# Optimization experiments

Hardware: AMD Instinct MI355X
Metric: run time of the kernel (lower is better)

Reference implementation:

```python
import math
import jax
import jax.numpy as jnp
from jax import lax

D_MODEL = 1024
BATCH = 8
SEQ = 2048
DEPTH = 2

GRID_W = 64
CTX_LEN = 256
N_MIXERS = 2
N_MLA = (DEPTH + 1) // 2
N_HYENA = DEPTH // 2

MLA_HEADS = 16
QK_NOPE = 64
QK_ROPE = 32
QK_DIM = QK_NOPE + QK_ROPE
V_HEAD = 64
Q_LORA = 512
KV_LORA = 256
ROPE_THETA = 10000.0
Q_BLOCK = 128

HY_BANDS = 16
HY_POS_DIM = 1 + 2 * HY_BANDS
HY_FILTER_HIDDEN = 64
HY_DECAY_SLOW = math.log(100.0) / 1.5
HY_DECAY_FAST = math.log(100.0) / 0.3
HY_FILTER_INIT = 0.02

D_FF = 2816

EPS = 1e-6
F32 = jnp.float32


def rmsnorm(x, g):
    xf = x.astype(F32)
    y = xf * lax.rsqrt(jnp.mean(xf * xf, axis=-1, keepdims=True) + EPS)
    return (y * g.astype(F32)).astype(x.dtype)


def modulate(h, shift, scale):
    return h * (1 + scale) + shift


def dwconv3(x, w, b):
    xp = jnp.pad(x, ((0, 0), (1, 1), (0, 0)))
    return xp[:, :-2] * w[0] + xp[:, 1:-1] * w[1] + xp[:, 2:] * w[2] + b


def axial_rope_tables(rows):
    row = jnp.repeat(jnp.arange(rows, dtype=F32), GRID_W)
    col = jnp.tile(jnp.arange(GRID_W, dtype=F32), rows)
    half = QK_ROPE // 2
    inv_freq = ROPE_THETA ** (-jnp.arange(0, half, 2, dtype=F32) / half)
    ang_r = row[:, None] * inv_freq
    ang_c = col[:, None] * inv_freq
    ang = jnp.concatenate([ang_r, ang_r, ang_c, ang_c], axis=-1)
    return jnp.cos(ang), jnp.sin(ang)


def apply_axial_rope(x, cos, sin):
    q = QK_ROPE // 4
    xf = x.astype(F32)
    rot = jnp.concatenate([-xf[..., q:2 * q], xf[..., :q], -xf[..., 3 * q:], xf[..., 2 * q:3 * q]], axis=-1)
    return (xf * cos + rot * sin).astype(x.dtype)


def mla_queries(h, w_dq, g_q, w_uq, cos, sin):
    B, L, _ = h.shape
    cq = rmsnorm(h @ w_dq, g_q)
    q = (cq @ w_uq).reshape(B, L, MLA_HEADS, QK_DIM)
    q_nope, q_pe = q[..., :QK_NOPE], q[..., QK_NOPE:]
    if cos is not None:
        q_pe = apply_axial_rope(q_pe, cos[None, :, None, :], sin[None, :, None, :])
    return jnp.concatenate([q_nope, q_pe], axis=-1)


def mla_keys_values(h, w_dkv, g_kv, w_uk, w_uv, cos, sin):
    B, L, _ = h.shape
    kv = h @ w_dkv
    ckv = rmsnorm(kv[..., :KV_LORA], g_kv)
    k_pe = kv[..., KV_LORA:]
    if cos is not None:
        k_pe = apply_axial_rope(k_pe, cos[None], sin[None])
    k_nope = (ckv @ w_uk).reshape(B, L, MLA_HEADS, QK_NOPE)
    v = (ckv @ w_uv).reshape(B, L, MLA_HEADS, V_HEAD)
    k_pe = jnp.broadcast_to(k_pe[:, :, None, :], (B, L, MLA_HEADS, QK_ROPE))
    return jnp.concatenate([k_nope, k_pe], axis=-1), v


def block_attention(q, k, v):
    B, Lq, H, dk = q.shape
    nblk = Lq // Q_BLOCK
    scale = 1.0 / math.sqrt(dk)
    qb = q.reshape(B, nblk, Q_BLOCK, H, dk).transpose(1, 0, 2, 3, 4)

    def one_block(qblk):
        s = jnp.einsum('bqhd,bkhd->bhqk', qblk, k).astype(F32) * scale
        p = jax.nn.softmax(s, axis=-1).astype(v.dtype)
        return jnp.einsum('bhqk,bkhd->bqhd', p, v)

    o = lax.map(one_block, qb)
    return o.transpose(1, 0, 2, 3, 4).reshape(B, Lq, H * v.shape[-1])


def hyena_pos_features(L):
    t = jnp.linspace(0.0, 1.0, L, dtype=F32)
    w = 2.0 * math.pi * jnp.arange(L, dtype=F32) / L
    f = jnp.linspace(1e-4, HY_BANDS - 1, HY_BANDS, dtype=F32)
    z = jnp.concatenate([t[:, None], jnp.cos(w[:, None] * f), -jnp.sin(w[:, None] * f)], axis=-1)
    return t, z


def hyena_filters(L, f_w1, f_b1, f_freq1, f_w2, f_b2, f_freq2, f_w3, decay):
    t, z = hyena_pos_features(L)
    h = jnp.sin(f_freq1.astype(F32) * (z @ f_w1.astype(F32) + f_b1.astype(F32)))
    h = jnp.sin(f_freq2.astype(F32) * (h @ f_w2.astype(F32) + f_b2.astype(F32)))
    h = h @ f_w3.astype(F32)
    window = jnp.exp(-t[:, None] * jnp.abs(decay.astype(F32))[None, :])
    d = h.shape[1] // 2
    return h[:, :d] * window, h[:, d:] * window


def two_sided_fftconv(u, h_fwd, h_bwd):
    L = u.shape[1]
    filt = jnp.concatenate([h_fwd, jnp.zeros((1, h_fwd.shape[1]), F32), h_bwd[1:][::-1]], axis=0)
    filt_f = jnp.fft.rfft(filt, n=2 * L, axis=0)
    u_f = jnp.fft.rfft(u.astype(F32), n=2 * L, axis=1)
    y = jnp.fft.irfft(u_f * filt_f[None], n=2 * L, axis=1)[:, :L]
    return y.astype(u.dtype)


def hyena_mixer(u, w_in, b_in, conv_w, conv_b, f_w1, f_b1, f_freq1, f_w2, f_b2, f_freq2, f_w3, decay, d_bias, w_out, b_out):
    L = u.shape[1]
    z = dwconv3(u @ w_in + b_in, conv_w, conv_b)
    x1, x2, v = jnp.split(z, 3, axis=-1)
    h_fwd, h_bwd = hyena_filters(L, f_w1, f_b1, f_freq1, f_w2, f_b2, f_freq2, f_w3, decay)
    v = v * x2
    y = (two_sided_fftconv(v, h_fwd, h_bwd) + v * d_bias) * x1
    return y @ w_out + b_out


def conv_ffn(h, w_up, conv_w, conv_b, w_down):
    z = dwconv3(h @ w_up, conv_w, conv_b)
    a, g = jnp.split(z, 2, axis=-1)
    return (jax.nn.silu(g) * a) @ w_down


def setup_inputs(seed: int = 0) -> dict:
    key = jax.random.key(seed)
    ks = jax.random.split(key, 40)
    D = D_MODEL

    def nrm(i, shape, scale):
        return jax.random.normal(ks[i], shape, F32) * scale

    def gain(i, shape):
        return 1.0 + nrm(i, shape, 0.05)

    decay_base = jnp.linspace(HY_DECAY_SLOW, HY_DECAY_FAST, D, dtype=F32)
    return {
        'x': nrm(0, (BATCH, SEQ, D), 1.0),
        'c': nrm(1, (BATCH, D), 1.0),
        'ctx': nrm(2, (BATCH, CTX_LEN, D), 1.0),
        'c_ctx': nrm(3, (D,), 1.0),
        'mod_w': nrm(4, (DEPTH, D, 6 * D), D ** -0.5),
        'mod_b': nrm(5, (DEPTH, 6 * D), 0.02),
        'norm_mix_g': gain(6, (DEPTH, D)),
        'norm_ffn_g': gain(7, (DEPTH, D)),
        'mla_w_dq': nrm(8, (N_MLA, D, Q_LORA), D ** -0.5),
        'mla_g_q': gain(9, (N_MLA, Q_LORA)),
        'mla_w_uq': nrm(10, (N_MLA, Q_LORA, MLA_HEADS * QK_DIM), Q_LORA ** -0.5),
        'mla_w_dkv': nrm(11, (N_MLA, D, KV_LORA + QK_ROPE), D ** -0.5),
        'mla_g_kv': gain(12, (N_MLA, KV_LORA)),
        'mla_w_uk': nrm(13, (N_MLA, KV_LORA, MLA_HEADS * QK_NOPE), KV_LORA ** -0.5),
        'mla_w_uv': nrm(14, (N_MLA, KV_LORA, MLA_HEADS * V_HEAD), KV_LORA ** -0.5),
        'mla_w_o': nrm(15, (N_MLA, MLA_HEADS * V_HEAD, D), (MLA_HEADS * V_HEAD) ** -0.5),
        'hy_w_in': nrm(16, (N_HYENA, D, 3 * D), D ** -0.5),
        'hy_b_in': nrm(17, (N_HYENA, 3 * D), 0.02),
        'hy_conv_w': nrm(18, (N_HYENA, 3, 3 * D), 3 ** -0.5),
        'hy_conv_b': nrm(19, (N_HYENA, 3 * D), 0.02),
        'hy_f_w1': nrm(20, (N_HYENA, HY_POS_DIM, HY_FILTER_HIDDEN), HY_POS_DIM ** -0.5),
        'hy_f_b1': nrm(21, (N_HYENA, HY_FILTER_HIDDEN), 0.1),
        'hy_f_freq1': gain(22, (N_HYENA, HY_FILTER_HIDDEN)),
        'hy_f_w2': nrm(23, (N_HYENA, HY_FILTER_HIDDEN, HY_FILTER_HIDDEN), HY_FILTER_HIDDEN ** -0.5),
        'hy_f_b2': nrm(24, (N_HYENA, HY_FILTER_HIDDEN), 0.1),
        'hy_f_freq2': gain(25, (N_HYENA, HY_FILTER_HIDDEN)),
        'hy_f_w3': nrm(26, (N_HYENA, HY_FILTER_HIDDEN, 2 * D), HY_FILTER_INIT),
        'hy_decay': decay_base[None, :] * (1.0 + nrm(27, (N_HYENA, D), 0.05)),
        'hy_d_bias': nrm(28, (N_HYENA, D), 1.0),
        'hy_w_out': nrm(29, (N_HYENA, D, D), D ** -0.5),
        'hy_b_out': nrm(30, (N_HYENA, D), 0.02),
        'ffn_w_up': nrm(31, (DEPTH, D, 2 * D_FF), D ** -0.5),
        'ffn_conv_w': nrm(32, (DEPTH, 3, 2 * D_FF), 3 ** -0.5),
        'ffn_conv_b': nrm(33, (DEPTH, 2 * D_FF), 0.02),
        'ffn_w_down': nrm(34, (DEPTH, D_FF, D), D_FF ** -0.5),
        'final_g': gain(35, (D,)),
    }


def reference(x, c, ctx, c_ctx, mod_w, mod_b, norm_mix_g, norm_ffn_g,
              mla_w_dq, mla_g_q, mla_w_uq, mla_w_dkv, mla_g_kv, mla_w_uk, mla_w_uv, mla_w_o,
              hy_w_in, hy_b_in, hy_conv_w, hy_conv_b, hy_f_w1, hy_f_b1, hy_f_freq1, hy_f_w2, hy_f_b2,
              hy_f_freq2, hy_f_w3, hy_decay, hy_d_bias, hy_w_out, hy_b_out,
              ffn_w_up, ffn_conv_w, ffn_conv_b, ffn_w_down, final_g):
    L = x.shape[1]
    ROWS = L // GRID_W
    cos, sin = axial_rope_tables(ROWS)
    silu_c = jax.nn.silu(c)
    silu_cc = jax.nn.silu(c_ctx)
    h_ctx = ctx
    for i in range(DEPTH):
        last = i == DEPTH - 1
        j = i // N_MIXERS
        mod_x = silu_c @ mod_w[i] + mod_b[i]
        mod_c = silu_cc @ mod_w[i] + mod_b[i]
        sh1, sc1, g1, sh2, sc2, g2 = [m[:, None, :] for m in jnp.split(mod_x, 6, axis=-1)]
        csh1, csc1, cg1, csh2, csc2, cg2 = jnp.split(mod_c, 6, axis=-1)
        hx = modulate(rmsnorm(x, norm_mix_g[i]), sh1, sc1)
        if i % N_MIXERS == 0:
            hc = modulate(rmsnorm(h_ctx, norm_mix_g[i]), csh1, csc1)
            qx = mla_queries(hx, mla_w_dq[j], mla_g_q[j], mla_w_uq[j], cos, sin)
            kx, vx = mla_keys_values(hx, mla_w_dkv[j], mla_g_kv[j], mla_w_uk[j], mla_w_uv[j], cos, sin)
            kc, vc = mla_keys_values(hc, mla_w_dkv[j], mla_g_kv[j], mla_w_uk[j], mla_w_uv[j], None, None)
            ox = block_attention(qx, jnp.concatenate([kc, kx], axis=1), jnp.concatenate([vc, vx], axis=1))
            x = x + g1 * (ox @ mla_w_o[j])
            if not last:
                qc = mla_queries(hc, mla_w_dq[j], mla_g_q[j], mla_w_uq[j], None, None)
                oc = block_attention(qc, kc, vc)
                h_ctx = h_ctx + cg1 * (oc @ mla_w_o[j])
        else:
            hy = (hy_w_in[j], hy_b_in[j], hy_conv_w[j], hy_conv_b[j], hy_f_w1[j], hy_f_b1[j], hy_f_freq1[j],
                  hy_f_w2[j], hy_f_b2[j], hy_f_freq2[j], hy_f_w3[j], hy_decay[j], hy_d_bias[j],
                  hy_w_out[j], hy_b_out[j])
            x = x + g1 * hyena_mixer(hx, *hy)
            if not last:
                hc = modulate(rmsnorm(h_ctx, norm_mix_g[i]), csh1, csc1)
                h_ctx = h_ctx + cg1 * hyena_mixer(hc, *hy)
        ffn = (ffn_w_up[i], ffn_conv_w[i], ffn_conv_b[i], ffn_w_down[i])
        x = x + g2 * conv_ffn(modulate(rmsnorm(x, norm_ffn_g[i]), sh2, sc2), *ffn)
        if not last:
            h_ctx = h_ctx + cg2 * conv_ffn(modulate(rmsnorm(h_ctx, norm_ffn_g[i]), csh2, csc2), *ffn)
    return rmsnorm(x, final_g)
```

## Files before the change

kernel.hip:

```cpp
#include <hip/hip_runtime.h>
#include <hip/hip_cooperative_groups.h>
#include <cstdio>
namespace cg = cooperative_groups;

typedef unsigned short bf16_t;
typedef short bf16x8 __attribute__((ext_vector_type(8)));
typedef float f32x4 __attribute__((ext_vector_type(4)));
typedef float f32x16 __attribute__((ext_vector_type(16)));

#define LDS_BYTES 163840
#define HALF_LDS 81920
#define NPHASE 19

struct P {
  const float *x, *c, *ctx, *c_ctx, *mod_w, *mod_b, *norm_mix_g, *norm_ffn_g;
  const float *w_dq, *g_q, *w_uq, *w_dkv, *g_kv, *w_uk, *w_uv, *w_o;
  const float *hy_w_in, *hy_b_in, *hy_conv_w, *hy_conv_b, *f_w1, *f_b1, *f_freq1, *f_w2, *f_b2, *f_freq2, *f_w3, *hy_decay, *hy_d_bias, *hy_w_out, *hy_b_out;
  const float *ffn_w_up, *ffn_conv_w, *ffn_conv_b, *ffn_w_down, *final_g;
  float* X;
  bf16_t *wt_dq, *wt_dkv, *wt_uq, *wt_uk, *wt_uv, *wt_o, *wt_hin, *wt_hout, *wt_up0, *wt_up1, *wt_dn0, *wt_dn1;
  float *modv, *rq, *rkv, *modp;
  unsigned* bar;
  bf16_t *wt_f3, *h2bf, *X16;
  bf16_t *Rf, *kpe, *hxc, *cq, *kv, *Q, *Kn, *Vt, *act, *x1h, *vvT, *Yp;
// ... 46 lines not shown
#pragma unroll
        for (unsigned j = 0; j < 16; ++j) { const unsigned c = xb_ld(&bar[XB_XCNT(j)]); sum += c; cnt += (c > 0u) ? 1u : 0u; mine = (j == x) ? c : mine; }
        if (sum == G) break;
        __builtin_amdgcn_s_sleep(1);
        if ((++sp & 255u) == 0u) { if (xb_ld(&bar[XB_TMO])) break; if (sp > XB_SPIN_CAP) { atomicAdd(&bar[XB_TMO], 1u); break; } }
    }
    nloc = mine > 0u ? mine : 1u; nx = cnt > 0u ? cnt : 1u;
}
__device__ __forceinline__ void xcd_barrier(const XcdBarrier& b) {
    asm volatile("s_waitcnt vmcnt(0)" ::: "memory");
    __syncthreads();
    if (threadIdx.x == 0) {
        unsigned* bar = b.bar;
        __builtin_amdgcn_s_waitcnt(0);
        unsigned nloc = b.st[0], nx = b.st[1];
        if (nloc == 0u) { xcd_barrier_complete(bar, b.x, nloc, nx); b.st[0] = nloc; b.st[1] = nx; }
        const unsigned old = xb_add(&bar[XB_XSUB(b.x)], 1u);
        const unsigned gen = old / nloc;
        if (old + 1u == (gen + 1u) * nloc) {
            __builtin_amdgcn_fence(__ATOMIC_RELEASE, "agent");
            asm volatile("s_waitcnt vmcnt(0)" ::: "memory");
            const unsigned og = xb_add(&bar[XB_TOP], 1u);
            const unsigned tg = og / nx;
            if (og + 1u == (tg + 1u) * nx) xb_add(&bar[XB_TOPGEN], 1u);
            else XB_SPIN(xb_ld(&bar[XB_TOPGEN]) == tg, bar);
            __builtin_amdgcn_fence(__ATOMIC_ACQUIRE, "agent");
            xb_add(&bar[XB_XGEN(b.x)], 1u);
            asm volatile("s_waitcnt vmcnt(0)" ::: "memory");
        } else {
            XB_SPIN(xb_ld(&bar[XB_XGEN(b.x)]) == gen, bar);
            __builtin_amdgcn_fence(__ATOMIC_ACQUIRE, "agent");
            asm volatile("s_waitcnt vmcnt(0)" ::: "memory");
        }
    }
    __syncthreads();
}

__device__ __forceinline__ void prep_weight_tile(CP& p, char* smem, int wt) {
  const int tid = get_tid();
  int id = 0;
  {
    const int cnt[13] = {64, 40, 96, 32, 32, 128, 384, 128, 704, 704, 352, 352, 32};
#pragma unroll
    for (int i = 0; i < 12; ++i) { if (id == i && wt >= cnt[i]) { wt -= cnt[i]; id = i + 1; } }
  }
  const float* src; int K, N; bf16_t* dst; const float* scale = nullptr; int perm = 0;
  switch (id) {
    case 0: src = p.w_dq; K = 1024; N = 512; dst = p.wt_dq; break;
    case 1: src = p.w_dkv; K = 1024; N = 288; dst = p.wt_dkv; break;
    case 2: src = p.w_uq; K = 512; N = 1536; dst = p.wt_uq; scale = p.g_q; break;
    case 3: src = p.w_uk; K = 256; N = 1024; dst = p.wt_uk; scale = p.g_kv; break;
    case 4: src = p.w_uv; K = 256; N = 1024; dst = p.wt_uv; scale = p.g_kv; break;
    case 5: src = p.w_o; K = 1024; N = 1024; dst = p.wt_o; break;
    case 6: src = p.hy_w_in; K = 1024; N = 3072; dst = p.wt_hin; perm = 2; break;
    case 7: src = p.hy_w_out; K = 1024; N = 1024; dst = p.wt_hout; break;
    case 8: src = p.ffn_w_up; K = 1024; N = 5632; dst = p.wt_up0; perm = 1; break;
    case 9: src = p.ffn_w_up + (size_t)1024 * 5632; K = 1024; N = 5632; dst = p.wt_up1; perm = 1; break;
    case 10: src = p.ffn_w_down; K = 2816; N = 1024; dst = p.wt_dn0; break;
    case 11: src = p.ffn_w_down + (size_t)2816 * 1024; K = 2816; N = 1024; dst = p.wt_dn1; break;
    default: src = p.f_w3; K = 64; N = 2048; dst = p.wt_f3; break;
  }
  const int ntn = (N + 63) >> 6;
  const int kt = wt / ntn, nt = wt - kt * ntn;
  const int k0 = kt * 128, n0 = nt * 64;
  int np0;
  if (perm == 1) { const int half = n0 / 2816, f = n0 - half * 2816; np0 = (f >> 6) * 128 + half * 64; }
  else if (perm == 2) { if (n0 < 1024) np0 = n0; else { const int m = n0 - 1024, half = m >> 10, f = m & 1023; np0 = 1024 + (f >> 6) * 128 + half * 64; } }
  else np0 = n0;
  bf16_t* t16 = (bf16_t*)smem;
  f32x4 v[8];
#pragma unroll
  for (int i = 0; i < 8; ++i) {
    const int idx = tid + 256 * i; const int kr = idx >> 4, c4 = idx & 15;
    v[i] = (f32x4){0.f, 0.f, 0.f, 0.f};
    if (n0 + 4 * c4 < N && k0 + kr < K) v[i] = *(const f32x4*)(src + (size_t)(k0 + kr) * N + n0 + 4 * c4);
  }
#pragma unroll
  for (int i = 0; i < 8; ++i) {
    const int idx = tid + 256 * i; const int kr = idx >> 4, c4 = idx & 15;
    const float sc = (scale && k0 + kr < K) ? scale[k0 + kr] : 1.f;
#pragma unroll
    for (int j = 0; j < 4; ++j) t16[(4 * c4 + j) * 136 + kr] = f2bf(v[i][j] * sc);
  }
  __syncthreads();
#pragma unroll
  for (int i = 0; i < 4; ++i) {
    const int idx = tid + 256 * i; const int n = idx >> 4, ch = idx & 15;
    if (n0 + n < N && k0 + ch * 8 < K) *(uint4*)(dst + (size_t)(np0 + n) * K + k0 + ch * 8) = *(const uint4*)(t16 + n * 136 + ch * 8);
  }
  __syncthreads();
}

__device__ __forceinline__ void prep_modvec(CP& p, char* smem, int it) {
  const int tid = get_tid();
  const int layer = it / 384, rem = it - layer * 384, cb = rem >> 2, ks = rem & 3;
  float* s_lds = (float*)smem;
  float* red = (float*)(smem + 12288);
  const int kbase = ks * 256;
  for (int idx = tid; idx < 9 * 256; idx += 256) {
    const int r = idx >> 8, k = idx & 255;
    const float v = r < 8 ? p.c[r * 1024 + kbase + k] : p.c_ctx[kbase + k];
    s_lds[k * 12 + r] = v / (1.f + __expf(-v));
  }
  __syncthreads();
  const int col = cb * 64 + (tid & 63), kg = tid >> 6;
  const float* W = p.mod_w + (size_t)layer * 1024 * 6144 + (size_t)kbase * 6144 + col;
  float acc[9];
// ... 212 lines not shown
      for (int q = 0; q < NP; ++q) t += part[(size_t)q * pstride + row];
      s = rsqrtf(t * inv_n + 1e-6f);
    }
    uint2 u; u.x = pack2(v[0] * s, v[1] * s); u.y = pack2(v[2] * s, v[3] * s);
    *(uint2*)(out + row * ld + col) = u;
  }
};
struct EpiDown {
  static constexpr int KIND = 0; static constexpr bool ROWSUM = true;
  bf16_t* out; int ld; int ostride; float* part; int nslots; bf16_t* kpe; int ropecol;
  __device__ __forceinline__ float c4(int g, int rig, int col, f32x4 v) const {
    const size_t row = (size_t)g * ostride + rig;
    if (kpe && col >= ropecol) {
      const int i0 = col - ropecol;
      f32x4 o = v;
      const float p0 = __shfl_xor(v[0], 32), p1 = __shfl_xor(v[1], 32), p2 = __shfl_xor(v[2], 32), p3 = __shfl_xor(v[3], 32);
      const float pv[4] = {p0, p1, p2, p3};
      if (rig >= 256) {
        const int t = rig - 256;
        const int quarter = i0 >> 3;
        const float pos = (quarter < 2) ? (float)(t >> 6) : (float)(t & 63);
#pragma unroll
        for (int j = 0; j < 4; ++j) {
          const int idx = (i0 & 7) + j;
          const float inv = exp2f(-(float)idx * (13.287712379549449f / 8.0f));
          const float ang = pos * inv;
          const float cs = __cosf(ang), sn = __sinf(ang);
          o[j] = v[j] * cs + ((quarter & 1) ? pv[j] : -pv[j]) * sn;
        }
      }
      uint2 u; u.x = pack2(o[0], o[1]); u.y = pack2(o[2], o[3]);
      *(uint2*)(kpe + row * 32 + i0) = u;
      return 0.f;
    }
    uint2 u; u.x = pack2(v[0], v[1]); u.y = pack2(v[2], v[3]);
    *(uint2*)(out + row * ld + col) = u;
    return v[0] * v[0] + v[1] * v[1] + v[2] * v[2] + v[3] * v[3];
  }
  __device__ __forceinline__ void rowsum(int g, int rig, int slot, float ss) const {
    if (slot < nslots) part[(size_t)slot * ((size_t)8 * ostride) + (size_t)g * ostride + rig] = ss;
  }
};
struct EpiVt {
  static constexpr int KIND = 1;
  bf16_t* out; const float* part;
  __device__ __forceinline__ void r4(int g, int rig, int col, f32x4 v) const {
    const size_t row = (size_t)g * 2304 + rig;
    const f32x4 t = *(const f32x4*)(part + row) + *(const f32x4*)(part + 18432 + row);
    f32x4 s;
#pragma unroll
    for (int j = 0; j < 4; ++j) s[j] = rsqrtf(t[j] * (1.0f / 256.0f) + 1e-6f);
    uint2 u; u.x = pack2(v[0] * s[0], v[1] * s[1]); u.y = pack2(v[2] * s[2], v[3] * s[3]);
    *(uint2*)(out + ((size_t)g * 1024 + col) * 2304 + rig) = u;
  }
};
struct EpiFilt {
  static constexpr int KIND = 1;
  bf16_t* Rf; const float* decay;
  __device__ __forceinline__ void r4(int g, int rig, int col, f32x4 v) const {
    const int c = col & 1023; const bool bwd = col >= 1024;
    const float dec = fabsf(decay[c]);
    bf16_t* rp = Rf + (size_t)c * 4096;
#pragma unroll
    for (int j = 0; j < 4; ++j) {
      const int t = rig + j;
      const float val = v[j] * __expf(-(float)t * (1.0f / 2047.0f) * dec);
      if (!bwd) rp[2048 - t] = f2bf(val);
      else if (t > 0) rp[2048 + t] = f2bf(val);
      else rp[0] = 0;
    }
  }
};
template <bool BASE_F32>
struct EpiResid {
  static constexpr int KIND = 0; static constexpr bool ROWSUM = false;
  bf16_t* X16; const void* base; const float* gate; const float* bias;
  __device__ __forceinline__ void c4(int g, int rig, int col, f32x4 v) const {
    const size_t o = ((size_t)g * 2048 + rig) * 1024 + col;
    f32x4 bs;
    if (BASE_F32) bs = *(const f32x4*)((const float*)base + o);
    else {
      const uint2 u = *(const uint2*)((const bf16_t*)base + o);
      bs[0] = bf2f((bf16_t)(u.x & 0xffff)); bs[1] = bf2f((bf16_t)(u.x >> 16)); bs[2] = bf2f((bf16_t)(u.y & 0xffff)); bs[3] = bf2f((bf16_t)(u.y >> 16));
    }
    const f32x4 gt = *(const f32x4*)(gate + (size_t)g * 6144 + col);
    f32x4 bi = {0.f, 0.f, 0.f, 0.f};
    if (bias) bi = *(const f32x4*)(bias + col);
    f32x4 r;
#pragma unroll
    for (int j = 0; j < 4; ++j) r[j] = bs[j] + gt[j] * (v[j] + bi[j]);
    uint2 w; w.x = pack2(r[0], r[1]); w.y = pack2(r[2], r[3]);
    *(uint2*)(X16 + o) = w;
  }
};
template <int MODE>
struct EpiConv {
  static constexpr int KIND = 2;
  const float* cw; const float* cb; int NC; const float* pre_bias;
  bf16_t* o0; bf16_t* o1;
  __device__ __forceinline__ int norig(int nt, int cl) const {
    if (MODE == 0) return (cl >> 6) * 2816 + nt * 64 + (cl & 63);
    if (nt < 8) return nt * 128 + cl;
    return 1024 + (cl >> 6) * 1024 + (nt - 8) * 64 + (cl & 63);
  }
  typedef float f32x2_t __attribute__((ext_vector_type(2)));
  static __device__ __forceinline__ f32x2_t ldz(const bf16_t* Z, int row, int col) {
// ... 310 lines not shown
      }
      const float mnew = mrun;
      float psum = 0.f;
      bf16x8 pf[4];
#pragma unroll
      for (int t2 = 0; t2 < 2; ++t2)
#pragma unroll
        for (int hf = 0; hf < 2; ++hf) {
          union { unsigned u[4]; bf16x8 v; } cvp;
#pragma unroll
          for (int i = 0; i < 4; ++i) {
            const float p0 = __builtin_amdgcn_exp2f(s[t2][hf * 8 + 2 * i] * cs - mnew);
            const float p1 = __builtin_amdgcn_exp2f(s[t2][hf * 8 + 2 * i + 1] * cs - mnew);
            psum += p0 + p1;
            cvp.u[i] = pack2(p0, p1);
          }
          pf[t2 * 2 + hf] = cvp.v;
        }
      lrun += psum;
#pragma unroll
      for (int dt = 0; dt < 2; ++dt)
#pragma unroll
        for (int s4 = 0; s4 < 4; ++s4) {
          const bf16_t* vp = Vs + (32 * dt + r) * 68 + 16 * s4 + 4 * hh;
          const uint2 lo = *(const uint2*)vp, hi = *(const uint2*)(vp + 8);
          union { uint4 u; bf16x8 v; } cv; cv.u.x = lo.x; cv.u.y = lo.y; cv.u.z = hi.x; cv.u.w = hi.y;
          oacc[dt] = __builtin_amdgcn_mfma_f32_32x32x16_bf16(cv.v, pf[s4], oacc[dt], 0, 0, 0);
        }
    }
    const float ltot = lrun + __shfl_xor(lrun, 32);
    const float inv = 1.f / ltot;
    bf16_t* op = p.hxc + xrow * 1024 + h * 64;
#pragma unroll
    for (int dt = 0; dt < 2; ++dt)
#pragma unroll
      for (int i4 = 0; i4 < 4; ++i4) {
        const int d = 32 * dt + 8 * i4 + 4 * hh;
        uint2 u; u.x = pack2(oacc[dt][4 * i4] * inv, oacc[dt][4 * i4 + 1] * inv); u.y = pack2(oacc[dt][4 * i4 + 2] * inv, oacc[dt][4 * i4 + 3] * inv);
        *(uint2*)(op + d) = u;
      }
  }
}

__device__ __forceinline__ void phase_hyconv(CP& p, char* smem) {
  bf16_t* cp = (bf16_t*)smem;
  bf16_t* Vl = (bf16_t*)(smem + 4 * 8256);
  const int tid = get_tid(), lane = tid & 63, w = tid >> 6, i16 = lane & 15, g4 = lane >> 4;
  const int si = (-i16) & 3;
  const int ocb = 64 * w;
  for (int c = get_bid(); c < 1024; c += VGRID) {
    __syncthreads();
#pragma unroll
    for (int i = 0; i < 2; ++i) { const int ch = tid + 256 * i; *(uint4*)(cp + ch * 8) = *(const uint4*)(p.Rf + (size_t)c * 4096 + ch * 8); }
#pragma unroll
    for (int i = 0; i < 8; ++i) {
      const int q = tid + 256 * i; const int b = q >> 8, l8 = q & 255; const int m1 = l8 >> 3, m2 = (l8 & 7) * 8;
      *(uint4*)(Vl + (8 + m1 * 8 + b) * 80 + m2) = *(const uint4*)(p.vvT + (size_t)c * 16384 + b * 2048 + l8 * 8);
    }
    if (tid < 144) {
      const int colp = tid / 9, part = tid - colp * 9;
      const int col = colp < 8 ? colp : 256 + colp;
      uint4 zz; zz.x = 0; zz.y = 0; zz.z = 0; zz.w = 0;
      *(uint4*)(Vl + col * 80 + part * 8) = zz;
    }
    __syncthreads();
#pragma unroll
    for (int s = 1; s < 4; ++s)
#pragma unroll
      for (int i = 0; i < 2; ++i) {
        const int ch = tid + 256 * i;
        unsigned e[8];
#pragma unroll
        for (int j = 0; j < 8; ++j) { const int idx = 8 * ch + s + j; e[j] = idx < 4096 ? (unsigned)cp[idx] : 0u; }
        uint4 u; u.x = e[0] | (e[1] << 16); u.y = e[2] | (e[3] << 16); u.z = e[4] | (e[5] << 16); u.w = e[6] | (e[7] << 16);
        *(uint4*)(cp + s * 4128 + 8 * ch) = u;
      }
    __syncthreads();
    const bf16_t* abase = cp + si * 4128 + (2048 - i16 - si + 8 * g4);
    f32x4 acc[4][4];
#pragma unroll
    for (int m = 0; m < 4; ++m)
#pragma unroll
      for (int n = 0; n < 4; ++n) acc[m][n] = (f32x4){0.f, 0.f, 0.f, 0.f};
    for (int dl = -31; dl <= 31; ++dl) {
      bf16x8 af[4][2];
#pragma unroll
      for (int mt = 0; mt < 4; ++mt)
#pragma unroll
        for (int kk = 0; kk < 2; ++kk) {
          const bf16_t* ap = abase - 64 * dl - 16 * mt + 32 * kk;
          const uint2 lo = *(const uint2*)ap, hi = *(const uint2*)(ap + 4);
          union { uint4 u; bf16x8 v; } cv; cv.u.x = lo.x; cv.u.y = lo.y; cv.u.z = hi.x; cv.u.w = hi.y;
          af[mt][kk] = cv.v;
        }
#pragma unroll
      for (int jt = 0; jt < 4; ++jt) {
        const int in0 = ocb + 16 * jt - 8 * dl;
        if (in0 >= -8 && in0 <= 248) {
          const bf16_t* bp = Vl + (in0 + 8 + i16) * 80 + 8 * g4;
          const bf16x8 b0 = *(const bf16x8*)bp, b1 = *(const bf16x8*)(bp + 32);
#pragma unroll
          for (int mt = 0; mt < 4; ++mt) {
            acc[mt][jt] = __builtin_amdgcn_mfma_f32_16x16x32_bf16(af[mt][0], b0, acc[mt][jt], 0, 0, 0);
            acc[mt][jt] = __builtin_amdgcn_mfma_f32_16x16x32_bf16(af[mt][1], b1, acc[mt][jt], 0, 0, 0);
          }
        }
      }
    }
    const float db = p.hy_d_bias[c];
#pragma unroll
    for (int mt = 0; mt < 4; ++mt)
#pragma unroll
      for (int jt = 0; jt < 4; ++jt) {
        const int col = ocb + 16 * jt + i16;
        const int n1 = col >> 3, b = col & 7;
        const int n2 = 16 * mt + 4 * g4;
        const uint2 vv = *(const uint2*)(Vl + (col + 8) * 80 + n2);
        const float y0 = acc[mt][jt][0] + bf2f((bf16_t)(vv.x & 0xffff)) * db;
        const float y1 = acc[mt][jt][1] + bf2f((bf16_t)(vv.x >> 16)) * db;
        const float y2 = acc[mt][jt][2] + bf2f((bf16_t)(vv.y & 0xffff)) * db;
        const float y3 = acc[mt][jt][3] + bf2f((bf16_t)(vv.y >> 16)) * db;
        uint2 u; u.x = pack2(y0, y1); u.y = pack2(y2, y3);
        *(uint2*)(p.Yp + (size_t)c * 16384 + b * 2048 + n1 * 64 + n2) = u;
      }
  }
}

__device__ __forceinline__ void phase_transmul(CP& p, char* smem) {
  bf16_t* tl = (bf16_t*)smem;
  const int tid = get_tid();
  for (int it = get_bid(); it < 4096; it += VGRID) {
    const int ct = it & 15, rt = it >> 4;
    const int c0 = ct * 64, r0 = rt * 64;
    __syncthreads();
#pragma unroll
    for (int i = 0; i < 2; ++i) {
      const int ci = tid + 256 * i; const int cc = ci >> 3, ch = ci & 7;
      const uint4 u = *(const uint4*)(p.Yp + (size_t)(c0 + cc) * 16384 + r0 + ch * 8);
      unsigned* d = (unsigned*)(tl + cc * 66 + ch * 8);
      d[0] = u.x; d[1] = u.y; d[2] = u.z; d[3] = u.w;
    }
    __syncthreads();
    const int row = tid >> 2, cq = tid & 3;
    const bf16_t* xp = p.x1h + (size_t)(r0 + row) * 1024 + c0 + cq * 16;
    const uint4 xa = *(const uint4*)xp, xb = *(const uint4*)(xp + 8);
    const unsigned xs[8] = {xa.x, xa.y, xa.z, xa.w, xb.x, xb.y, xb.z, xb.w};
    unsigned o[8];
#pragma unroll
    for (int j = 0; j < 8; ++j) {
      const float y0 = bf2f(tl[(cq * 16 + 2 * j) * 66 + row]) * bf2f((bf16_t)(xs[j] & 0xffff));
      const float y1 = bf2f(tl[(cq * 16 + 2 * j + 1) * 66 + row]) * bf2f((bf16_t)(xs[j] >> 16));
      o[j] = pack2(y0, y1);
    }
    bf16_t* op = p.hxc + (size_t)(r0 + row) * 1024 + c0 + cq * 16;
    uint4 oa; oa.x = o[0]; oa.y = o[1]; oa.z = o[2]; oa.w = o[3];
    uint4 ob; ob.x = o[4]; ob.y = o[5]; ob.z = o[6]; ob.w = o[7];
    *(uint4*)op = oa; *(uint4*)(op + 8) = ob;
  }
}

__global__ void __launch_bounds__(512, 2) mega(P p_arg) {
  __shared__ __attribute__((aligned(16))) char smem[LDS_BYTES];
  cg::grid_group grid = cg::this_grid();
  const int G = gridDim.x;
  CP* pp = (CP*)__builtin_amdgcn_kernarg_segment_ptr();
  const int ph0 = pp->ph0, ph1 = pp->ph1;
  volatile LAS unsigned* xst = (volatile LAS unsigned*)(smem + LDS_BYTES - 16);
  if (threadIdx.x == 0) { xst[0] = 0u; xst[1] = 0u; }
  __syncthreads();
  const XcdBarrier xb = xcd_barrier_post(pp->bar, xst);
  if (ph0 <= 0 && 0 < ph1) {
    asm volatile("" : "+s"(pp));
    CP& p = *pp;
    const int bid = get_rbid();
    const int vid0 = (G & 7) ? bid : ((bid & 7) * (G >> 3) + (bid >> 3));
    const int hb = get_hb();
    char* smem_h = smem + hb * HALF_LDS; (void)smem_h;
    const float* mv0 = p.modv; const float* mv1 = p.modv + (size_t)9 * 6144;
    (void)mv0; (void)mv1; (void)vid0;
    phase_prep(p, smem_h);
    if (0 + 1 < ph1) { if (ph1 > 1000) grid.sync(); else xcd_barrier(xb); }
  }
  if (ph0 <= 1 && 1 < ph1) {
    asm volatile("" : "+s"(pp));
    CP& p = *pp;
    const int bid = get_rbid();
    const int vid0 = (G & 7) ? bid : ((bid & 7) * (G >> 3) + (bid >> 3));
    const int hb = get_hb();
    char* smem_h = smem + hb * HALF_LDS; (void)smem_h;
    const float* mv0 = p.modv; const float* mv1 = p.modv + (size_t)9 * 6144;
    (void)mv0; (void)mv1; (void)vid0;
    phase_normmod_kv(p);
    if (1 + 1 < ph1) { if (ph1 > 1000) grid.sync(); else xcd_barrier(xb); }
  }
  if (ph0 <= 2 && 2 < ph1) {
    asm volatile("" : "+s"(pp));
    CP& p = *pp;
    const int bid = get_rbid();
    const int vid0 = (G & 7) ? bid : ((bid & 7) * (G >> 3) + (bid >> 3));
    const int hb = get_hb();
    char* smem_h = smem + hb * HALF_LDS; (void)smem_h;
    const float* mv0 = p.modv; const float* mv1 = p.modv + (size_t)9 * 6144;
    (void)mv0; (void)mv1; (void)vid0;
    {
        EpiDown e1{p.cq, 512, 2048, p.rq, 4, nullptr, 1 << 30};
// ... 65 lines not shown
  }
  if (ph0 <= 8 && 8 < ph1) {
    asm volatile("" : "+s"(pp));
    CP& p = *pp;
    const int bid = get_rbid();
    const int vid0 = (G & 7) ? bid : ((bid & 7) * (G >> 3) + (bid >> 3));
    const int hb = get_hb();
    char* smem_h = smem + hb * HALF_LDS; (void)smem_h;
    const float* mv0 = p.modv; const float* mv1 = p.modv + (size_t)9 * 6144;
    (void)mv0; (void)mv1; (void)vid0;
    {
        EpiConv<0> e{p.ffn_conv_w, p.ffn_conv_b, 5632, nullptr, p.act, nullptr};
        gemm_job<true>(smem, p.hxc, 1024, p.wt_up0, 1024, 5632, 17, 2048, 0, 126, 1, 2048, 136, 0, vid0, G, e);
      }
    if (8 + 1 < ph1) { if (ph1 > 1000) grid.sync(); else xcd_barrier(xb); }
  }
  if (ph0 <= 9 && 9 < ph1) {
    asm volatile("" : "+s"(pp));
    CP& p = *pp;
    const int bid = get_rbid();
    const int vid0 = (G & 7) ? bid : ((bid & 7) * (G >> 3) + (bid >> 3));
    const int hb = get_hb();
    char* smem_h = smem + hb * HALF_LDS; (void)smem_h;
    const float* mv0 = p.modv; const float* mv1 = p.modv + (size_t)9 * 6144;
    (void)mv0; (void)mv1; (void)vid0;
    {
        EpiResid<false> e{p.X16, p.X16, mv0 + 5 * 1024, nullptr};
        gemm_job<true>(smem, p.act, 2816, p.wt_dn0, 2816, 1024, 16, 2048, 0, 128, 0, 2048, 128, 0, vid0, G, e);
      }
    if (9 + 1 < ph1) { if (ph1 > 1000) grid.sync(); else xcd_barrier(xb); }
  }
  if (ph0 <= 10 && 10 < ph1) {
    asm volatile("" : "+s"(pp));
    CP& p = *pp;
    const int bid = get_rbid();
    const int vid0 = (G & 7) ? bid : ((bid & 7) * (G >> 3) + (bid >> 3));
    const int hb = get_hb();
    char* smem_h = smem + hb * HALF_LDS; (void)smem_h;
    const float* mv0 = p.modv; const float* mv1 = p.modv + (size_t)9 * 6144;
    (void)mv0; (void)mv1; (void)vid0;
    phase_normmod_x(p, p.norm_mix_g + 1024, 1, 0);
    if (10 + 1 < ph1) { if (ph1 > 1000) grid.sync(); else xcd_barrier(xb); }
  }
  if (ph0 <= 11 && 11 < ph1) {
    asm volatile("" : "+s"(pp));
    CP& p = *pp;
    const int bid = get_rbid();
    const int vid0 = (G & 7) ? bid : ((bid & 7) * (G >> 3) + (bid >> 3));
    const int hb = get_hb();
    char* smem_h = smem + hb * HALF_LDS; (void)smem_h;
    const float* mv0 = p.modv; const float* mv1 = p.modv + (size_t)9 * 6144;
    (void)mv0; (void)mv1; (void)vid0;
    {
        EpiConv<1> e{p.hy_conv_w, p.hy_conv_b, 3072, p.hy_b_in, p.x1h, p.vvT};
        gemm_job<true>(smem, p.hxc, 1024, p.wt_hin, 1024, 3072, 17, 2048, 0, 126, 1, 2048, 136, 0, vid0, G, e);
      }
    if (11 + 1 < ph1) { if (ph1 > 1000) grid.sync(); else xcd_barrier(xb); }
  }
  if (ph0 <= 12 && 12 < ph1) {
    asm volatile("" : "+s"(pp));
    CP& p = *pp;
    const int bid = get_rbid();
    const int vid0 = (G & 7) ? bid : ((bid & 7) * (G >> 3) + (bid >> 3));
    const int hb = get_hb();
    char* smem_h = smem + hb * HALF_LDS; (void)smem_h;
    const float* mv0 = p.modv; const float* mv1 = p.modv + (size_t)9 * 6144;
    (void)mv0; (void)mv1; (void)vid0;
    phase_hyconv(p, smem_h);
    if (12 + 1 < ph1) { if (ph1 > 1000) grid.sync(); else xcd_barrier(xb); }
  }
  if (ph0 <= 13 && 13 < ph1) {
    asm volatile("" : "+s"(pp));
    CP& p = *pp;
    const int bid = get_rbid();
    const int vid0 = (G & 7) ? bid : ((bid & 7) * (G >> 3) + (bid >> 3));
    const int hb = get_hb();
    char* smem_h = smem + hb * HALF_LDS; (void)smem_h;
    const float* mv0 = p.modv; const float* mv1 = p.modv + (size_t)9 * 6144;
    (void)mv0; (void)mv1; (void)vid0;
    phase_transmul(p, smem_h);
    if (13 + 1 < ph1) { if (ph1 > 1000) grid.sync(); else xcd_barrier(xb); }
  }
  if (ph0 <= 14 && 14 < ph1) {
    asm volatile("" : "+s"(pp));
    CP& p = *pp;
    const int bid = get_rbid();
    const int vid0 = (G & 7) ? bid : ((bid & 7) * (G >> 3) + (bid >> 3));
    const int hb = get_hb();
    char* smem_h = smem + hb * HALF_LDS; (void)smem_h;
    const float* mv0 = p.modv; const float* mv1 = p.modv + (size_t)9 * 6144;
    (void)mv0; (void)mv1; (void)vid0;
    {
        EpiResid<false> e{p.X16, p.X16, mv1 + 2 * 1024, p.hy_b_out};
        gemm_job<true>(smem, p.hxc, 1024, p.wt_hout, 1024, 1024, 16, 2048, 0, 128, 0, 2048, 128, 0, vid0, G, e);
      }
    if (14 + 1 < ph1) { if (ph1 > 1000) grid.sync(); else xcd_barrier(xb); }
  }
  if (ph0 <= 15 && 15 < ph1) {
    asm volatile("" : "+s"(pp));
    CP& p = *pp;
    const int bid = get_rbid();
    const int vid0 = (G & 7) ? bid : ((bid & 7) * (G >> 3) + (bid >> 3));
    const int hb = get_hb();
    char* smem_h = smem + hb * HALF_LDS; (void)smem_h;
    const float* mv0 = p.modv; const float* mv1 = p.modv + (size_t)9 * 6144;
    (void)mv0; (void)mv1; (void)vid0;
    phase_normmod_x(p, p.norm_ffn_g + 1024, 1, 3);
    if (15 + 1 < ph1) { if (ph1 > 1000) grid.sync(); else xcd_barrier(xb); }
// ... 42 lines not shown
  }
}

extern "C" void kernel_launch(void* const* d_in, const int* in_sizes, int n_in, void* d_out, int out_size, void* d_ws, size_t ws_size, hipStream_t stream) {
  static int grid_blocks = 0;
  if (!grid_blocks) {
    int dev = 0, cus = 0, per_cu = 0;
    hipGetDevice(&dev);
    hipDeviceGetAttribute(&cus, hipDeviceAttributeMultiprocessorCount, dev);
    hipOccupancyMaxActiveBlocksPerMultiprocessor(&per_cu, (const void*)mega, 512, 0);
    per_cu = 1;
    grid_blocks = cus * per_cu;
  }
  P p{};
  const float** in = (const float**)&p;
  for (int i = 0; i < 36; ++i) in[i] = (const float*)d_in[i];
  p.X = (float*)d_out;
  char* ws = (char*)d_ws; size_t off = 0;
  auto take = [&](size_t bytes) { char* r = ws + off; off += (bytes + 255) & ~(size_t)255; return r; };
  p.wt_dq = (bf16_t*)take((size_t)512 * 1024 * 2);
  p.wt_dkv = (bf16_t*)take((size_t)288 * 1024 * 2);
  p.wt_uq = (bf16_t*)take((size_t)1536 * 512 * 2);
  p.wt_uk = (bf16_t*)take((size_t)1024 * 256 * 2);
  p.wt_uv = (bf16_t*)take((size_t)1024 * 256 * 2);
  p.wt_o = (bf16_t*)take((size_t)1024 * 1024 * 2);
  p.wt_hin = (bf16_t*)take((size_t)3072 * 1024 * 2);
  p.wt_hout = (bf16_t*)take((size_t)1024 * 1024 * 2);
  p.wt_up0 = (bf16_t*)take((size_t)5632 * 1024 * 2);
  p.wt_up1 = (bf16_t*)take((size_t)5632 * 1024 * 2);
  p.wt_dn0 = (bf16_t*)take((size_t)1024 * 2816 * 2);
  p.wt_dn1 = (bf16_t*)take((size_t)1024 * 2816 * 2);
  p.modv = (float*)take((size_t)2 * 9 * 6144 * 4);
  p.rq = (float*)take((size_t)4 * 16384 * 4);
  p.rkv = (float*)take((size_t)2 * 18432 * 4);
  p.modp = (float*)take((size_t)4 * 110592 * 4);
  p.bar = (unsigned*)take((size_t)XCD_BAR_WORDS * 4);
  p.wt_f3 = (bf16_t*)take((size_t)2048 * 64 * 2);
  p.h2bf = (bf16_t*)take((size_t)2048 * 64 * 2);
  p.Rf = (bf16_t*)take((size_t)1024 * 4096 * 2);
  p.kpe = (bf16_t*)take((size_t)18432 * 32 * 2);
  p.hxc = (bf16_t*)take((size_t)18432 * 1024 * 2);
  const size_t ubase = off;
  p.cq = (bf16_t*)take((size_t)16384 * 512 * 2);
  p.kv = (bf16_t*)take((size_t)18432 * 288 * 2);
  p.Q = (bf16_t*)take((size_t)16384 * 1536 * 2);
  p.Kn = (bf16_t*)take((size_t)18432 * 1024 * 2);
  p.Vt = (bf16_t*)take((size_t)18432 * 1024 * 2);
  const size_t uend1 = off;
  p.X16 = (bf16_t*)(ws + ubase + (size_t)104857600);
  off = ubase;
  p.act = (bf16_t*)take((size_t)16384 * 2816 * 2);
  off = ubase;
  p.x1h = (bf16_t*)take((size_t)16384 * 1024 * 2);
  p.vvT = (bf16_t*)take((size_t)16384 * 1024 * 2);
  p.Yp = (bf16_t*)take((size_t)16384 * 1024 * 2);
  if (uend1 > ws_size) { fprintf(stderr, "workspace too small: need %zu have %zu\n", uend1, ws_size); return; }
  p.ph0 = 0; p.ph1 = NPHASE;
  if (hipMemsetAsync(p.bar, 0, (size_t)XCD_BAR_WORDS * 4, stream) != hipSuccess) { fprintf(stderr, "memset failed\n"); return; }
  void* args[] = {&p};
  hipError_t e = hipLaunchCooperativeKernel((const void*)mega, dim3(grid_blocks), dim3(512), args, 0, stream);
  if (e != hipSuccess) fprintf(stderr, "cooperative launch failed: %s (grid %d)\n", hipGetErrorString(e), grid_blocks);
}
```

Measured before the change: 1.679 ms.

## Move Hyena short depthwise conv out of in-projection GEMM epilogue into consumers

```diff
diff --git a/kernel.hip b/kernel.hip
--- a/kernel.hip
+++ b/kernel.hip
@@ -122,7 +122,7 @@
     case 3: src = p.w_uk; K = 256; N = 1024; dst = p.wt_uk; scale = p.g_kv; break;
     case 4: src = p.w_uv; K = 256; N = 1024; dst = p.wt_uv; scale = p.g_kv; break;
     case 5: src = p.w_o; K = 1024; N = 1024; dst = p.wt_o; break;
-    case 6: src = p.hy_w_in; K = 1024; N = 3072; dst = p.wt_hin; perm = 2; break;
+    case 6: src = p.hy_w_in; K = 1024; N = 3072; dst = p.wt_hin; break;
     case 7: src = p.hy_w_out; K = 1024; N = 1024; dst = p.wt_hout; break;
     case 8: src = p.ffn_w_up; K = 1024; N = 5632; dst = p.wt_up0; perm = 1; break;
     case 9: src = p.ffn_w_up + (size_t)1024 * 5632; K = 1024; N = 5632; dst = p.wt_up1; perm = 1; break;
@@ -441,6 +441,25 @@
     for (int j = 0; j < 4; ++j) s[j] = rsqrtf(t[j] * (1.0f / 256.0f) + 1e-6f);
     uint2 u; u.x = pack2(v[0] * s[0], v[1] * s[1]); u.y = pack2(v[2] * s[2], v[3] * s[3]);
     *(uint2*)(out + ((size_t)g * 1024 + col) * 2304 + rig) = u;
+  }
+};
+struct EpiBiasStore {
+  static constexpr int KIND = 0; static constexpr bool ROWSUM = false;
+  bf16_t* out; int ld; const float* bias;
+  __device__ __forceinline__ void c4(int g, int rig, int col, f32x4 v) const {
+    const size_t row = (size_t)g * 2048 + rig;
+    const f32x4 b4 = *(const f32x4*)(bias + col);
+    uint2 u; u.x = pack2(v[0] + b4[0], v[1] + b4[1]); u.y = pack2(v[2] + b4[2], v[3] + b4[3]);
+    *(uint2*)(out + row * ld + col) = u;
+  }
+};
+struct EpiBiasT {
+  static constexpr int KIND = 1;
+  bf16_t* out; const float* bias;
+  __device__ __forceinline__ void r4(int g, int rig, int col, f32x4 v) const {
+    const float b = bias[col];
+    uint2 u; u.x = pack2(v[0] + b, v[1] + b); u.y = pack2(v[2] + b, v[3] + b);
+    *(uint2*)(out + (size_t)col * 16384 + (size_t)g * 2048 + rig) = u;
   }
 };
 struct EpiFilt {
@@ -857,10 +876,40 @@
     __syncthreads();
 #pragma unroll
     for (int i = 0; i < 2; ++i) { const int ch = tid + 256 * i; *(uint4*)(cp + ch * 8) = *(const uint4*)(p.Rf + (size_t)c * 4096 + ch * 8); }
-#pragma unroll
-    for (int i = 0; i < 8; ++i) {
-      const int q = tid + 256 * i; const int b = q >> 8, l8 = q & 255; const int m1 = l8 >> 3, m2 = (l8 & 7) * 8;
-      *(uint4*)(Vl + (8 + m1 * 8 + b) * 80 + m2) = *(const uint4*)(p.vvT + (size_t)c * 16384 + b * 2048 + l8 * 8);
+    {
+      const float a0 = p.hy_conv_w[1024 + c], a1 = p.hy_conv_w[3072 + 1024 + c], a2 = p.hy_conv_w[2 * 3072 + 1024 + c], ab = p.hy_conv_b[1024 + c];
+      const float v0 = p.hy_conv_w[2048 + c], v1 = p.hy_conv_w[3072 + 2048 + c], v2 = p.hy_conv_w[2 * 3072 + 2048 + c], vb = p.hy_conv_b[2048 + c];
+#pragma unroll 2
+      for (int i = 0; i < 8; ++i) {
+        const int q = tid + 256 * i; const int b = q >> 8, l8 = q & 255; const int m1 = l8 >> 3, m2 = (l8 & 7) * 8;
+        const int l0 = l8 * 8;
+        const bf16_t* z2 = p.vvT + (size_t)c * 16384 + b * 2048;
+        const bf16_t* zv = p.vvT + (size_t)(1024 + c) * 16384 + b * 2048;
+        const uint4 u2 = *(const uint4*)(z2 + l0), uv = *(const uint4*)(zv + l0);
+        float e2[10], ev[10];
+        const int lp = l0 > 0 ? l0 - 1 : 0, ln = l0 + 8 < 2048 ? l0 + 8 : 2047;
+        const float pm = l0 > 0 ? 1.f : 0.f, nm = l0 + 8 < 2048 ? 1.f : 0.f;
+        const bf16_t q2p = z2[lp], qvp = zv[lp], q2n = z2[ln], qvn = zv[ln];
+        e2[0] = bf2f(q2p) * pm; ev[0] = bf2f(qvp) * pm;
+        e2[9] = bf2f(q2n) * nm; ev[9] = bf2f(qvn) * nm;
+        const unsigned w2[4] = {u2.x, u2.y, u2.z, u2.w}, wv[4] = {uv.x, uv.y, uv.z, uv.w};
+#pragma unroll
+        for (int j = 0; j < 4; ++j) {
+          e2[1 + 2 * j] = __uint_as_float(w2[j] << 16); e2[2 + 2 * j] = __uint_as_float(w2[j] & 0xffff0000u);
+          ev[1 + 2 * j] = __uint_as_float(wv[j] << 16); ev[2 + 2 * j] = __uint_as_float(wv[j] & 0xffff0000u);
+        }
+        unsigned o[4];
+#pragma unroll
+        for (int j = 0; j < 4; ++j) {
+          const float xa = a0 * e2[2 * j] + a1 * e2[2 * j + 1] + a2 * e2[2 * j + 2] + ab;
+          const float xb = a0 * e2[2 * j + 1] + a1 * e2[2 * j + 2] + a2 * e2[2 * j + 3] + ab;
+          const float ya = v0 * ev[2 * j] + v1 * ev[2 * j + 1] + v2 * ev[2 * j + 2] + vb;
+          const float yb = v0 * ev[2 * j + 1] + v1 * ev[2 * j + 2] + v2 * ev[2 * j + 3] + vb;
+          o[j] = pack2(xa * ya, xb * yb);
+        }
+        uint4 ou; ou.x = o[0]; ou.y = o[1]; ou.z = o[2]; ou.w = o[3];
+        *(uint4*)(Vl + (8 + m1 * 8 + b) * 80 + m2) = ou;
+      }
     }
     if (tid < 144) {
       const int colp = tid / 9, part = tid - colp * 9;
@@ -947,15 +996,34 @@
     }
     __syncthreads();
     const int row = tid >> 2, cq = tid & 3;
-    const bf16_t* xp = p.x1h + (size_t)(r0 + row) * 1024 + c0 + cq * 16;
+    const int grow = r0 + row, pos = grow & 2047;
+    const int cbase = c0 + cq * 16;
+    const bf16_t* xp = p.x1h + (size_t)grow * 1024 + cbase;
+    uint4 zero4; zero4.x = 0; zero4.y = 0; zero4.z = 0; zero4.w = 0;
     const uint4 xa = *(const uint4*)xp, xb = *(const uint4*)(xp + 8);
+    const bf16_t* xpp = pos > 0 ? xp - 1024 : xp;
+    const bf16_t* xpn = pos < 2047 ? xp + 1024 : xp;
+    const float pmk = pos > 0 ? 1.f : 0.f, nmk = pos < 2047 ? 1.f : 0.f;
+    const uint4 pa = *(const uint4*)xpp, pb = *(const uint4*)(xpp + 8);
+    const uint4 na = *(const uint4*)xpn, nb = *(const uint4*)(xpn + 8);
+    (void)zero4;
     const unsigned xs[8] = {xa.x, xa.y, xa.z, xa.w, xb.x, xb.y, xb.z, xb.w};
+    const unsigned ps[8] = {pa.x, pa.y, pa.z, pa.w, pb.x, pb.y, pb.z, pb.w};
+    const unsigned ns[8] = {na.x, na.y, na.z, na.w, nb.x, nb.y, nb.z, nb.w};
     unsigned o[8];
 #pragma unroll
-    for (int j = 0; j < 8; ++j) {
-      const float y0 = bf2f(tl[(cq * 16 + 2 * j) * 66 + row]) * bf2f((bf16_t)(xs[j] & 0xffff));
-      const float y1 = bf2f(tl[(cq * 16 + 2 * j + 1) * 66 + row]) * bf2f((bf16_t)(xs[j] >> 16));
-      o[j] = pack2(y0, y1);
+    for (int j4 = 0; j4 < 4; ++j4) {
+      const f32x4 w0 = *(const f32x4*)(p.hy_conv_w + cbase + 4 * j4) * pmk, w1 = *(const f32x4*)(p.hy_conv_w + 3072 + cbase + 4 * j4);
+      const f32x4 w2 = *(const f32x4*)(p.hy_conv_w + 2 * 3072 + cbase + 4 * j4) * nmk, wb = *(const f32x4*)(p.hy_conv_b + cbase + 4 * j4);
+#pragma unroll
+      for (int jj = 0; jj < 2; ++jj) {
+        const int j = 2 * j4 + jj;
+        const float x0 = w0[2 * jj] * __uint_as_float(ps[j] << 16) + w1[2 * jj] * __uint_as_float(xs[j] << 16) + w2[2 * jj] * __uint_as_float(ns[j] << 16) + wb[2 * jj];
+        const float x1 = w0[2 * jj + 1] * __uint_as_float(ps[j] & 0xffff0000u) + w1[2 * jj + 1] * __uint_as_float(xs[j] & 0xffff0000u) + w2[2 * jj + 1] * __uint_as_float(ns[j] & 0xffff0000u) + wb[2 * jj + 1];
+        const float y0 = bf2f(tl[(cq * 16 + 2 * j) * 66 + row]) * x0;
+        const float y1 = bf2f(tl[(cq * 16 + 2 * j + 1) * 66 + row]) * x1;
+        o[j] = pack2(y0, y1);
+      }
     }
     bf16_t* op = p.hxc + (size_t)(r0 + row) * 1024 + c0 + cq * 16;
     uint4 oa; oa.x = o[0]; oa.y = o[1]; oa.z = o[2]; oa.w = o[3];
@@ -1127,8 +1195,10 @@
     const float* mv0 = p.modv; const float* mv1 = p.modv + (size_t)9 * 6144;
     (void)mv0; (void)mv1; (void)vid0;
     {
-        EpiConv<1> e{p.hy_conv_w, p.hy_conv_b, 3072, p.hy_b_in, p.x1h, p.vvT};
-        gemm_job<true>(smem, p.hxc, 1024, p.wt_hin, 1024, 3072, 17, 2048, 0, 126, 1, 2048, 136, 0, vid0, G, e);
+        EpiBiasStore e1{p.x1h, 1024, p.hy_b_in};
+        gemm_job<true>(smem, p.hxc, 1024, p.wt_hin, 1024, 1024, 16, 2048, 0, 128, 0, 2048, 128, 0, vid0, G, e1);
+        EpiBiasT e2{p.vvT, p.hy_b_in + 1024};
+        gemm_job<false>(smem, p.hxc, 1024, p.wt_hin + (size_t)1024 * 1024, 1024, 2048, 16, 2048, 0, 128, 0, 2048, 128, 64 * 4, vid0, G, e2);
       }
     if (11 + 1 < ph1) { if (ph1 > 1000) grid.sync(); else xcd_barrier(xb); }
   }
@@ -1277,8 +1347,8 @@
   p.act = (bf16_t*)take((size_t)16384 * 2816 * 2);
   off = ubase;
   p.x1h = (bf16_t*)take((size_t)16384 * 1024 * 2);
-  p.vvT = (bf16_t*)take((size_t)16384 * 1024 * 2);
-  p.Yp = (bf16_t*)take((size_t)16384 * 1024 * 2);
+  p.vvT = (bf16_t*)take((size_t)2 * 16384 * 1024 * 2);
+  p.Yp = p.vvT;
   if (uend1 > ws_size) { fprintf(stderr, "workspace too small: need %zu have %zu\n", uend1, ws_size); return; }
   p.ph0 = 0; p.ph1 = NPHASE;
   if (hipMemsetAsync(p.bar, 0, (size_t)XCD_BAR_WORDS * 4, stream) != hipSuccess) { fprintf(stderr, "memset failed\n"); return; }
```

After: 1.637 ms. 2.5% less time.
